# Performance work log

Hardware: AMD Instinct MI355X
Metric: run time of the kernel (lower is better)

## Reference

```python
import math
import jax
import jax.numpy as jnp
from jax import lax

D_MODEL = 1024
BATCH = 8
SEQ = 2048
DEPTH = 4

GRID_W = 64
CTX_LEN = 256
N_MIXERS = 3
D_FF = 4 * D_MODEL
NORM_EPS = 1e-6
ROPE_BASE = 10000.0

A_HEADS = 8
A_DQK = D_MODEL // (2 * A_HEADS)
A_DV = D_MODEL // A_HEADS
A_CHUNK = 128
A_IN = 2 * A_HEADS * A_DQK + A_HEADS * A_DV + D_MODEL + 4 * A_HEADS

SWA_HEADS = 16
SWA_KV_HEADS = 4
SWA_DH = D_MODEL // SWA_HEADS
SWA_GROUP = SWA_HEADS // SWA_KV_HEADS
WINDOW = 128
SWA_BLOCK = WINDOW
SWA_IN = (SWA_HEADS + 2 * SWA_KV_HEADS) * SWA_DH

DIFF_HEADS = 8
DIFF_DH = D_MODEL // (2 * DIFF_HEADS)
DIFF_DV = 2 * DIFF_DH
DIFF_BLOCK = 128
DIFF_IN = 4 * DIFF_HEADS * DIFF_DH + DIFF_HEADS * DIFF_DV

N_MLSTM = (DEPTH + N_MIXERS - 1) // N_MIXERS
N_SWA = (DEPTH + N_MIXERS - 2) // N_MIXERS
N_DIFF = (DEPTH + N_MIXERS - 3) // N_MIXERS


F32 = jnp.float32


def _rms_norm(x, g):
    xf = x.astype(F32)
    y = xf * lax.rsqrt(jnp.mean(xf * xf, axis=-1, keepdims=True) + NORM_EPS)
    return (y * g.astype(F32)).astype(x.dtype)


def _modulate(x, shift, scale):
    return x * (1.0 + scale) + shift


def _sq_relu_mlp(u, w1, w2):
    return jnp.square(jax.nn.relu(u @ w1)) @ w2


def _axial_rope_tables(n_tok, head_dim):
    rows = n_tok // GRID_W
    row = jnp.repeat(jnp.arange(rows, dtype=jnp.int32), GRID_W).astype(F32)
    col = jnp.tile(jnp.arange(GRID_W, dtype=jnp.int32), rows).astype(F32)
    quarter = head_dim // 4
    inv = ROPE_BASE ** (-jnp.arange(quarter, dtype=F32) / quarter)
    ang = jnp.concatenate([row[:, None] * inv, col[:, None] * inv], axis=-1)
    return jnp.cos(ang), jnp.sin(ang)


def _apply_rope(x, cos, sin):
    half = x.shape[-1] // 2
    x1, x2 = x[..., :half], x[..., half:]
    cs = cos[:, None, :].astype(x.dtype)
    sn = sin[:, None, :].astype(x.dtype)
    return jnp.concatenate([x1 * cs - x2 * sn, x1 * sn + x2 * cs], axis=-1)


def _to_chunks(t):
    bsz, n, h = t.shape[:3]
    t = t.reshape((bsz, n // A_CHUNK, A_CHUNK, h) + t.shape[3:])
    return jnp.moveaxis(t, 3, 1)


def _from_chunks(t):
    t = jnp.moveaxis(t, 1, 3)
    return t.reshape((t.shape[0], t.shape[1] * t.shape[2]) + t.shape[3:])


def _mlstm_direction(q, k, v, log_i, log_f, state, need_out):
    k_c, v_c = _to_chunks(k), _to_chunks(v)
    li, lf = _to_chunks(log_i), _to_chunks(log_f)
    b = jnp.cumsum(lf, axis=-1)
    b_last = b[..., -1]
    a = b_last[..., None] - b + li
    g = jnp.max(a, axis=-1)
    w = jnp.exp(a - g[..., None])
    kv = jnp.einsum("bhcs,bhcsd,bhcse->bhcde", w, k_c, v_c)
    kn = jnp.einsum("bhcs,bhcsd->bhcd", w, k_c)

    def step(carry, xs):
        c_st, n_st, m_st = carry
        bl, gj, kvj, knj = xs
        m_new = jnp.maximum(bl + m_st, gj)
        decay = jnp.exp(bl + m_st - m_new)
        inject = jnp.exp(gj - m_new)
        c_new = decay[..., None, None] * c_st + inject[..., None, None] * kvj
        n_new = decay[..., None] * n_st + inject[..., None] * knj
        return (c_new, n_new, m_new), (c_st, n_st, m_st)

    xs = (jnp.moveaxis(b_last, 2, 0), jnp.moveaxis(g, 2, 0), jnp.moveaxis(kv, 2, 0), jnp.moveaxis(kn, 2, 0))
    final, starts = lax.scan(step, state, xs)
    if not need_out:
        return None, final
    c0 = jnp.moveaxis(starts[0], 0, 2)
    n0 = jnp.moveaxis(starts[1], 0, 2)
    m0 = jnp.moveaxis(starts[2], 0, 2)
    q_c = _to_chunks(q)
    L = q_c.shape[-2]
    d = b[..., :, None] - b[..., None, :] + li[..., None, :]
    d = jnp.where(jnp.tril(jnp.ones((L, L), dtype=bool)), d, -jnp.inf)
    inter = b + m0[..., None]
    m_t = jnp.maximum(jnp.max(d, axis=-1), inter)
    wq = jnp.exp(d - m_t[..., None]) * jnp.einsum("bhctd,bhcsd->bhcts", q_c, k_c)
    carry_w = jnp.exp(inter - m_t)
    num = jnp.einsum("bhcts,bhcse->bhcte", wq, v_c) + carry_w[..., None] * jnp.einsum("bhctd,bhcde->bhcte", q_c, c0)
    den = jnp.sum(wq, axis=-1) + carry_w * jnp.einsum("bhctd,bhcd->bhct", q_c, n0)
    h = num / jnp.maximum(jnp.abs(den), jnp.exp(-m_t))[..., None]
    return _from_chunks(h), final


def _mlstm_mixer(u_ctx, u_lat, w_in, gate_b, head_norm, w_out, need_ctx):
    qk = A_HEADS * A_DQK
    vd = A_HEADS * A_DV
    splits = [qk, 2 * qk, 2 * qk + vd, 2 * qk + vd + D_MODEL]

    def project(u):
        bsz, n = u.shape[:2]
        q, k, v, o, gates = jnp.split(u @ w_in, splits, axis=-1)
        q = q.astype(F32).reshape(bsz, n, A_HEADS, A_DQK)
        k = k.astype(F32).reshape(bsz, n, A_HEADS, A_DQK) * (A_DQK ** -0.5)
        v = v.astype(F32).reshape(bsz, n, A_HEADS, A_DV)
        gates = gates.astype(F32).reshape(bsz, n, 4, A_HEADS) + gate_b.astype(F32)
        fwd = (gates[:, :, 0], jax.nn.log_sigmoid(gates[:, :, 1]))
        bwd = (gates[:, :, 2], jax.nn.log_sigmoid(gates[:, :, 3]))
        return q, k, v, o, fwd, bwd

    def flip(t):
        return jnp.flip(t, axis=1)

    cq, ck, cv, co, cf, cb = project(u_ctx)
    lq, lk, lv, lo, lf, lb = project(u_lat)
    bsz = u_lat.shape[0]
    zero = (jnp.zeros((bsz, A_HEADS, A_DQK, A_DV), F32), jnp.zeros((bsz, A_HEADS, A_DQK), F32),
            jnp.zeros((bsz, A_HEADS), F32))
    hcf, st_f = _mlstm_direction(cq, ck, cv, cf[0], cf[1], zero, need_ctx)
    hcb, st_b = _mlstm_direction(flip(cq), flip(ck), flip(cv), flip(cb[0]), flip(cb[1]), zero, need_ctx)
    hlf, _ = _mlstm_direction(lq, lk, lv, lf[0], lf[1], st_f, True)
    hlb, _ = _mlstm_direction(flip(lq), flip(lk), flip(lv), flip(lb[0]), flip(lb[1]), st_b, True)

    def finish(hf, hb, o):
        hs = hf + flip(hb)
        hn = hs * lax.rsqrt(jnp.mean(hs * hs, axis=-1, keepdims=True) + NORM_EPS)
        hn = hn * head_norm.astype(F32).reshape(A_HEADS, A_DV)
        bsz_, n = hs.shape[:2]
        return (hn.reshape(bsz_, n, vd).astype(o.dtype) * jax.nn.sigmoid(o)) @ w_out

    y_lat = finish(hlf, hlb, lo)
    y_ctx = finish(hcf, hcb, co) if need_ctx else None
    return y_lat, y_ctx


def _swa_mixer(u_ctx, u_lat, w_in, sink, w_out, cos, sin, need_ctx):
    scale = SWA_DH ** -0.5
    sink_g = sink.astype(F32).reshape(SWA_KV_HEADS, SWA_GROUP)[:, :, None]

    def project(u):
        bsz, n = u.shape[:2]
        q, k, v = jnp.split(u @ w_in, [SWA_HEADS * SWA_DH, (SWA_HEADS + SWA_KV_HEADS) * SWA_DH], axis=-1)
        return (q.reshape(bsz, n, SWA_HEADS, SWA_DH), k.reshape(bsz, n, SWA_KV_HEADS, SWA_DH),
                v.reshape(bsz, n, SWA_KV_HEADS, SWA_DH))

    cq, ck, cv = project(u_ctx)
    lq, lk, lv = project(u_lat)
    lq = _apply_rope(lq, cos, sin)
    lk = _apply_rope(lk, cos, sin)
    bsz, n_tok = u_lat.shape[:2]
    nb = n_tok // SWA_BLOCK
    kp = jnp.pad(lk, ((0, 0), (SWA_BLOCK, SWA_BLOCK), (0, 0), (0, 0)))
    vp = jnp.pad(lv, ((0, 0), (SWA_BLOCK, SWA_BLOCK), (0, 0), (0, 0)))
    q_blocks = jnp.moveaxis(lq.reshape(bsz, nb, SWA_BLOCK, SWA_KV_HEADS, SWA_GROUP, SWA_DH), 1, 0)
    q_idx = jnp.arange(SWA_BLOCK)[:, None]
    k_idx = jnp.arange(3 * SWA_BLOCK)[None, :]
    rel = k_idx - SWA_BLOCK - q_idx

    def block(args):
        j, qb = args
        kb = lax.dynamic_slice_in_dim(kp, j * SWA_BLOCK, 3 * SWA_BLOCK, axis=1)
        vb = lax.dynamic_slice_in_dim(vp, j * SWA_BLOCK, 3 * SWA_BLOCK, axis=1)
        kpos = j * SWA_BLOCK - SWA_BLOCK + k_idx
        valid = (jnp.abs(rel) <= WINDOW) & (kpos >= 0) & (kpos < n_tok)
        s_lat = jnp.einsum("bqhgd,bkhd->bhgqk", qb, kb).astype(F32) * scale
        s_lat = jnp.where(valid, s_lat, -jnp.inf)
        s_ctx = jnp.einsum("bqhgd,bchd->bhgqc", qb, ck).astype(F32) * scale
        m = jnp.maximum(jnp.maximum(jnp.max(s_lat, -1), jnp.max(s_ctx, -1)), sink_g)
        p_lat = jnp.exp(s_lat - m[..., None])
        p_ctx = jnp.exp(s_ctx - m[..., None])
        den = jnp.sum(p_lat, -1) + jnp.sum(p_ctx, -1) + jnp.exp(sink_g - m)
        o = jnp.einsum("bhgqk,bkhd->bqhgd", p_lat, vb) + jnp.einsum("bhgqc,bchd->bqhgd", p_ctx, cv)
        return o / jnp.moveaxis(den, 3, 1)[..., None]

    o_lat = lax.map(block, (jnp.arange(nb), q_blocks))
    o_lat = jnp.moveaxis(o_lat, 0, 1).reshape(bsz, n_tok, SWA_HEADS * SWA_DH)
    y_lat = o_lat.astype(u_lat.dtype) @ w_out
    if not need_ctx:
        return y_lat, None
    n_ctx = u_ctx.shape[1]
    cqg = cq.reshape(bsz, n_ctx, SWA_KV_HEADS, SWA_GROUP, SWA_DH)
    s = jnp.einsum("bqhgd,bchd->bhgqc", cqg, ck).astype(F32) * scale
    m = jnp.maximum(jnp.max(s, -1), sink_g)
    p = jnp.exp(s - m[..., None])
    den = jnp.sum(p, -1) + jnp.exp(sink_g - m)
    o_ctx = jnp.einsum("bhgqc,bchd->bqhgd", p, cv) / jnp.moveaxis(den, 3, 1)[..., None]
    y_ctx = o_ctx.reshape(bsz, n_ctx, SWA_HEADS * SWA_DH).astype(u_ctx.dtype) @ w_out
    return y_lat, y_ctx


def _diff_mixer(u_ctx, u_lat, w_in, lam_q1, lam_k1, lam_q2, lam_k2, head_norm, w_out, cos, sin,
                layer_idx, need_ctx):
    scale = DIFF_DH ** -0.5
    lam_init = 0.8 - 0.6 * math.exp(-0.3 * layer_idx)
    lam = (jnp.exp(jnp.sum(lam_q1.astype(F32) * lam_k1.astype(F32)))
           - jnp.exp(jnp.sum(lam_q2.astype(F32) * lam_k2.astype(F32))) + lam_init)
    qk = 2 * DIFF_HEADS * DIFF_DH

    def project(u, rope):
        bsz, n = u.shape[:2]
        q, k, v = jnp.split(u @ w_in, [qk, 2 * qk], axis=-1)
        q = q.reshape(bsz, n, 2 * DIFF_HEADS, DIFF_DH)
        k = k.reshape(bsz, n, 2 * DIFF_HEADS, DIFF_DH)
        if rope:
            q = _apply_rope(q, cos, sin)
            k = _apply_rope(k, cos, sin)
        return (q.reshape(bsz, n, DIFF_HEADS, 2, DIFF_DH), k.reshape(bsz, n, DIFF_HEADS, 2, DIFF_DH),
                v.reshape(bsz, n, DIFF_HEADS, DIFF_DV))

    def finish(o, dtype):
        od = o[:, :, :, 0] - lam * o[:, :, :, 1]
# ... rest of the reference not shown
```

## Files before the change

kernel.hip:

```cpp
#include <hip/hip_runtime.h>
#include <hip/hip_cooperative_groups.h>
#include <cstdio>
#include <cstdint>
namespace cg = cooperative_groups;
namespace pg8 {
#define PG8_LAS __attribute__((address_space(3)))
typedef unsigned short bf16_t;
typedef short bf16x8 __attribute__((ext_vector_type(8)));
typedef float f32x4 __attribute__((ext_vector_type(4)));
typedef unsigned u32x4 __attribute__((ext_vector_type(4)));
constexpr int BM = 256, BK = 64, HALF = 128, HTB = HALF * BK * 2  , STAGE_BYTES = 8 * HTB, NXCD = 8, WGM = 8;

__host__ __device__ __forceinline__ int lds_byte(int r, int c) { const int st = (r >> 4) * 2 + (c >> 5), rr = r & 15, cc = c & 31, ob = rr * 64 + cc * 2; return st * 1024 + (ob ^ (((ob >> 9) & 1) << 5)); }
__host__ __device__ __forceinline__ void stage_rc(int b, int& R, int& C) { const int st = b / 1024, sb = b % 1024, swz = sb ^ (((sb >> 9) & 1) << 5); R = (st >> 1) * 16 + swz / 64; C = (st & 1) * 32 + (swz % 64) / 2; }
__host__ __device__ __forceinline__ int perm32(int rho) { const int n = rho >> 4, i = rho & 15; return 8 * (i >> 2) + 4 * n + (i & 3); }

struct Unit { int pm, pn; };
struct Gemm { const bf16_t* A; const bf16_t* Bt; int M, N, K; };

struct StaticOrder {
    int nM, nN, nwg, G, c;
    __host__ __device__ void init(int M, int N, int G_, int c_) { nM = M / BM; nN = N / BM; nwg = nM * nN; G = G_; c = c_; }
    __host__ __device__ bool next(int i, Unit& u) const {
        const long L = (long)i * G + c; if (L >= nwg) return false;
        int wgid = (int)L; { const int q = nwg / NXCD, r = nwg % NXCD, xcd = wgid % NXCD, off = wgid / NXCD; wgid = (xcd < r ? xcd * (q + 1) : r * (q + 1) + (xcd - r) * q) + off; }
        const int nig = WGM * nN, gid = wgid / nig, fm = gid * WGM, gsz = (nM - fm) < WGM ? (nM - fm) : WGM;
        u.pm = fm + ((wgid % nig) % gsz); u.pn = (wgid % nig) / gsz; return true;
    }
    __device__ __forceinline__ void a_ready(const Unit&) const {}
    __device__ __forceinline__ void done(const Unit&) const {}
};

__device__ __forceinline__ unsigned cvt_pk_bf16(float lo, float hi) { unsigned r; asm volatile("v_cvt_pk_bf16_f32 %0, %1, %2" : "=v"(r) : "v"(lo), "v"(hi)); return r; }
template <class Epi, class Sched, bool ALIGN_EPI = false, bool SP2 = false>
__device__ __forceinline__ void gemm_phase(PG8_LAS unsigned char* lds, const Gemm g, const Sched& S, const Epi& E) {
    int tid_o = threadIdx.x; asm volatile("" : "+v"(tid_o)); const int tid = tid_o, wid = __builtin_amdgcn_readfirstlane(tid >> 6), lane = tid & 63, wr = wid >> 2, wc = wid & 3, fr = lane & 15, fq = lane >> 4;
    const int K = g.K, nt = K / BK;
    unsigned voffA[2], voffB[2];
#pragma unroll
    for (int i = 0; i < 2; ++i) { int R, C; stage_rc(tid * 16 + i * 8192, R, C); const int Rb = Epi::PERM ? ((R & ~31) + perm32(R & 31)) : R;
        voffA[i] = (unsigned)(R * K + C) * 2u; voffB[i] = (unsigned)(Rb * K + C) * 2u; }
    const size_t kstep = (size_t)(BK * 2);
    const size_t hstep = (size_t)HALF * K * 2;
    const size_t tstep = 2 * hstep;
    const unsigned ldsw = (unsigned)wid * 1024u;
    const int aoff = lds_byte(wr * 64 + fr, fq * 8), boff = lds_byte(wc * 32 + fr, fq * 8);
#define PG8_SA(b, h) (((b) * 2 + (h)) * HTB)
#define PG8_SB(b, h) ((4 + (b) * 2 + (h)) * HTB)
#define PG8_STAGE(bufoff, gbase, voff) do { _Pragma("unroll") for (int _i = 0; _i < 2; ++_i) \
        __builtin_amdgcn_global_load_lds((const unsigned*)((const char*)(gbase) + (voff)[_i]), (PG8_LAS unsigned*)(lds + (bufoff) + ldsw + _i * 8192), 16, 0, 0); } while (0)
#define PG8_LDA(dst, b, h) do { _Pragma("unroll") for (int m = 0; m < 4; ++m) _Pragma("unroll") for (int k = 0; k < 2; ++k) dst[m][k] = *(const PG8_LAS bf16x8*)(lds + PG8_SA(b, h) + aoff + m * 2048 + k * 1024); } while (0)
#define PG8_LDB(dst, b, h) do { _Pragma("unroll") for (int n = 0; n < 2; ++n) _Pragma("unroll") for (int k = 0; k < 2; ++k) dst[n][k] = *(const PG8_LAS bf16x8*)(lds + PG8_SB(b, h) + boff + n * 2048 + k * 1024); } while (0)
#define PG8_MMA(ai, bj, At, Bt) do { __builtin_amdgcn_s_setprio(1); _Pragma("unroll") for (int m = 0; m < 4; ++m) _Pragma("unroll") for (int n = 0; n < 2; ++n) _Pragma("unroll") for (int k = 0; k < 2; ++k) \
        acc[ai][bj][m][n] = __builtin_amdgcn_mfma_f32_16x16x32_bf16(Bt[n][k], At[m][k], acc[ai][bj][m][n], 0, 0, 0); __builtin_amdgcn_s_setprio(0); } while (0)
#define PG8_WAIT_V(n) asm volatile("s_waitcnt vmcnt(" #n ")" ::: "memory")
#define PG8_WAIT_L(n) asm volatile("s_waitcnt lgkmcnt(" #n ")" ::: "memory")
#define PG8_BAR __builtin_amdgcn_s_barrier()
#define PG8_SCHED __builtin_amdgcn_sched_barrier(0)
    Unit cur, nxt; int ui = 0;
    if (!S.next(0, cur)) return;
    f32x4 acc[2][2][4][2];
#pragma unroll
    for (int a = 0; a < 2; ++a)
#pragma unroll
        for (int b = 0; b < 2; ++b)
#pragma unroll
            for (int m = 0; m < 4; ++m)
#pragma unroll
                for (int n = 0; n < 2; ++n) acc[a][b][m][n] = (f32x4){0.f, 0.f, 0.f, 0.f};
    bf16x8 At[4][2], B0[2][2], B1[2][2];
    const char* cA = (const char*)g.A + (size_t)cur.pm * tstep; const char* cB = (const char*)g.Bt + (size_t)cur.pn * tstep;
    S.a_ready(cur);
    if constexpr (SP2) {
        PG8_STAGE(PG8_SB(0, 0), cB, voffB); PG8_STAGE(PG8_SB(0, 1), cB + hstep, voffB); PG8_STAGE(PG8_SA(0, 0), cA, voffA); PG8_STAGE(PG8_SA(0, 1), cA + hstep, voffA);
        if (wr == 1) PG8_BAR;
        PG8_WAIT_V(2); PG8_BAR;
        PG8_STAGE(PG8_SB(1, 0), cB + kstep, voffB); PG8_STAGE(PG8_SA(1, 0), cA + kstep, voffA); PG8_STAGE(PG8_SB(1, 1), cB + hstep + kstep, voffB);
        PG8_WAIT_V(6); PG8_BAR;
    } else {
        PG8_STAGE(PG8_SB(0, 0), cB, voffB); PG8_STAGE(PG8_SA(0, 0), cA, voffA); PG8_STAGE(PG8_SB(0, 1), cB + hstep, voffB); PG8_STAGE(PG8_SA(0, 1), cA + hstep, voffA);
        if (wr == 1) PG8_BAR;
        PG8_WAIT_V(4); PG8_BAR;
        PG8_STAGE(PG8_SB(1, 0), cB + kstep, voffB); PG8_STAGE(PG8_SA(1, 0), cA + kstep, voffA); PG8_STAGE(PG8_SB(1, 1), cB + hstep + kstep, voffB);
        PG8_WAIT_V(6); PG8_BAR;
    }
    for (;;) {
        const bool has_next = S.next(ui + 1, nxt);
        const char* nA = has_next ? (const char*)g.A + (size_t)nxt.pm * tstep : cA; const char* nB = has_next ? (const char*)g.Bt + (size_t)nxt.pn * tstep : cB;
        for (int t = 0; t < nt; t += 2) {
            const bool last = (t == nt - 2);
            const char* a1 = cA + (size_t)(t + 1) * kstep;
            const char* a2 = last ? nA : cA + (size_t)(t + 2) * kstep; const char* b2 = last ? nB : cB + (size_t)(t + 2) * kstep;
            const char* a3 = a2 + kstep; const char* b3 = b2 + kstep;
            if (last && has_next) S.a_ready(nxt);
            if constexpr (SP2) {
            PG8_LDB(B0, 0, 0); PG8_LDB(B1, 0, 1); PG8_SCHED; PG8_LDA(At, 0, 0); PG8_STAGE(PG8_SA(1, 1), a1 + hstep, voffA);
            PG8_WAIT_V(8); PG8_WAIT_L(0); PG8_BAR; PG8_MMA(0, 0, At, B0); PG8_MMA(0, 1, At, B1); PG8_BAR; PG8_SCHED;
            PG8_LDA(At, 0, 1); PG8_STAGE(PG8_SB(0, 0), b2, voffB); PG8_STAGE(PG8_SB(0, 1), b2 + hstep, voffB); PG8_STAGE(PG8_SA(0, 0), a2, voffA);
            PG8_WAIT_V(8); PG8_WAIT_L(0); PG8_BAR; PG8_MMA(1, 0, At, B0); PG8_MMA(1, 1, At, B1); PG8_BAR; PG8_SCHED;
            PG8_LDB(B0, 1, 0); PG8_LDB(B1, 1, 1); PG8_SCHED; PG8_LDA(At, 1, 0); PG8_STAGE(PG8_SA(0, 1), a2 + hstep, voffA);
            PG8_WAIT_V(8); PG8_WAIT_L(0); PG8_BAR; PG8_MMA(0, 0, At, B0); PG8_MMA(0, 1, At, B1); PG8_BAR; PG8_SCHED;
            PG8_LDA(At, 1, 1); PG8_STAGE(PG8_SB(1, 0), b3, voffB); PG8_STAGE(PG8_SB(1, 1), b3 + hstep, voffB); PG8_STAGE(PG8_SA(1, 0), a3, voffA);
            PG8_WAIT_V(8); PG8_WAIT_L(0); PG8_BAR; PG8_MMA(1, 0, At, B0); PG8_MMA(1, 1, At, B1); PG8_BAR; PG8_SCHED;
            } else {
            PG8_LDB(B0, 0, 0); PG8_SCHED; PG8_LDA(At, 0, 0); PG8_STAGE(PG8_SA(1, 1), a1 + hstep, voffA);
            PG8_WAIT_L(8); PG8_BAR; PG8_WAIT_L(0); PG8_MMA(0, 0, At, B0); PG8_BAR; PG8_SCHED;
            PG8_LDB(B1, 0, 1); PG8_STAGE(PG8_SB(0, 0), b2, voffB);
            PG8_BAR; PG8_WAIT_L(0); PG8_MMA(0, 1, At, B1); PG8_BAR;
            PG8_LDA(At, 0, 1); PG8_STAGE(PG8_SA(0, 0), a2, voffA);
            PG8_BAR; PG8_WAIT_L(0); PG8_MMA(1, 0, At, B0); PG8_BAR; PG8_SCHED;
            PG8_STAGE(PG8_SB(0, 1), b2 + hstep, voffB);
            PG8_WAIT_V(6); PG8_BAR; PG8_MMA(1, 1, At, B1); PG8_BAR;
            PG8_LDB(B0, 1, 0); PG8_SCHED; PG8_LDA(At, 1, 0); PG8_STAGE(PG8_SA(0, 1), a2 + hstep, voffA);
            PG8_WAIT_L(8); PG8_BAR; PG8_WAIT_L(0); PG8_MMA(0, 0, At, B0); PG8_BAR; PG8_SCHED;
            PG8_LDB(B1, 1, 1); PG8_STAGE(PG8_SB(1, 0), b3, voffB);
            PG8_BAR; PG8_WAIT_L(0); PG8_MMA(0, 1, At, B1); PG8_BAR;
            PG8_LDA(At, 1, 1); PG8_STAGE(PG8_SA(1, 0), a3, voffA);
            PG8_BAR; PG8_WAIT_L(0); PG8_MMA(1, 0, At, B0); PG8_BAR; PG8_SCHED;
            PG8_STAGE(PG8_SB(1, 1), b3 + hstep, voffB);
            PG8_WAIT_V(6); PG8_BAR; PG8_MMA(1, 1, At, B1); PG8_BAR;
            }
        }
        if constexpr (ALIGN_EPI) { if (wr == 0) PG8_BAR; }
        if constexpr (!Epi::AFTER_DRAIN) { E(acc, cur, wr, wc, fr, fq); S.done(cur); }
        if (!has_next) break;
#pragma unroll
        for (int a = 0; a < 2; ++a)
#pragma unroll
            for (int b = 0; b < 2; ++b)
#pragma unroll
                for (int m = 0; m < 4; ++m)
#pragma unroll
                    for (int n = 0; n < 2; ++n) acc[a][b][m][n] = (f32x4){0.f, 0.f, 0.f, 0.f};
        cur = nxt; cA = nA; cB = nB; ++ui;
        if constexpr (ALIGN_EPI) { if (wr == 1) PG8_BAR; }
    }
    PG8_WAIT_V(0);
    if constexpr (!ALIGN_EPI) { if (wr == 0) PG8_BAR; }
    PG8_BAR;
    if constexpr (Epi::AFTER_DRAIN) { E.fused(acc, cur, wr, wc, fr, fq, lds, wid, lane); S.done(cur); }
#undef PG8_SA
// ... 76 lines not shown
                    }
                    u32x4 w; w.x = pk2(v0[0], v0[1]); w.y = pk2(v0[2], v0[3]); w.z = pk2(v1[0], v1[1]); w.w = pk2(v1[2], v1[3]);
                    *(u32x4*)(rowp + bj * 128) = w;
                }
            }
    }
};
struct EpiSqRelu {
    static constexpr bool PERM = true, AFTER_DRAIN = false;
    bf16_t* O; int ldc;
    DI void operator()(const f32x4 (&acc)[2][2][4][2], const pg8::Unit& u, int wr, int wc, int fr, int fq) const {
        const int row0 = u.pm * 256 + wr * 64 + fr, col0 = u.pn * 256 + wc * 32 + 8 * fq;
#pragma unroll
        for (int ai = 0; ai < 2; ++ai)
#pragma unroll
            for (int m = 0; m < 4; ++m) {
                bf16_t* rowp = O + (size_t)(row0 + ai * 128 + m * 16) * ldc + col0;
#pragma unroll
                for (int bj = 0; bj < 2; ++bj) {
                    f32x4 v0 = acc[ai][bj][m][0], v1 = acc[ai][bj][m][1];
#pragma unroll
                    for (int e = 0; e < 4; ++e) { float a = fmaxf(v0[e], 0.f), b = fmaxf(v1[e], 0.f); v0[e] = a * a; v1[e] = b * b; }
                    u32x4 w; w.x = pk2(v0[0], v0[1]); w.y = pk2(v0[2], v0[3]); w.z = pk2(v1[0], v1[1]); w.w = pk2(v1[2], v1[3]);
                    *(u32x4*)(rowp + bj * 128) = w;
                }
            }
    }
};
struct EpiResid {
    static constexpr bool PERM = true, AFTER_DRAIN = false;
    float* hlat; float* hctx; const float* gate_base; float gscale;
    DI void operator()(const f32x4 (&acc)[2][2][4][2], const pg8::Unit& u, int wr, int wc, int fr, int fq) const {
        const int idx = u.pm < 64 ? (u.pm >> 3) : 8;
        float* hb = u.pm < 64 ? hlat + (size_t)u.pm * 256 * DM : hctx + (size_t)(u.pm - 64) * 256 * DM;
        const int col0 = u.pn * 256 + wc * 32 + 8 * fq;
        const float* gp = gate_base + idx * 6144 + col0;
        float* rowp0 = hb + (size_t)(wr * 64 + fr) * DM + col0;
#pragma unroll
        for (int bj = 0; bj < 2; ++bj)
#pragma unroll
            for (int n = 0; n < 2; ++n) {
                const f32x4 g = *(const f32x4*)(gp + bj * 128 + 4 * n) * gscale;
#pragma unroll
                for (int ai = 0; ai < 2; ++ai)
#pragma unroll
                    for (int m = 0; m < 4; ++m) {
                        float* p = rowp0 + (size_t)(ai * 128 + m * 16) * DM + bj * 128 + 4 * n;
                        f32x4 h0 = *(f32x4*)p; h0 = h0 + g * acc[ai][bj][m][n]; *(f32x4*)p = h0;
                    }
            }
    }
};

DI void norm_row(const float* hrow, const float* g, const float* shift, const float* scale, bf16_t* orow, int lane) {
    const f32x4* xr = (const f32x4*)hrow + lane;
    f32x4 v[4]; float s = 0.f;
#pragma unroll
    for (int j = 0; j < 4; ++j) { v[j] = xr[64 * j]; s += (v[j][0] * v[j][0] + v[j][1] * v[j][1]) + (v[j][2] * v[j][2] + v[j][3] * v[j][3]); }
    const float rstd = 1.f / sqrtf(wave_sum(s) * (1.f / DM) + EPS);
    u32x2* o8 = (u32x2*)orow + lane;
#pragma unroll
    for (int j = 0; j < 4; ++j) {
        const f32x4 gg = ((const f32x4*)g)[lane + 64 * j];
        f32x4 y = v[j] * rstd * gg;
        if (shift) { const f32x4 sh = ((const f32x4*)shift)[lane + 64 * j], sc = ((const f32x4*)scale)[lane + 64 * j]; y = y * (sc + 1.f) + sh; }
        u32x2 w; w.x = pk2(y[0], y[1]); w.y = pk2(y[2], y[3]); o8[64 * j] = w;
    }
}
struct ConvDesc { const float* W; bf16_t* WT; int K, Nsrc, Ndst, rope_cols, sc_lo, sc_hi; };
DI void conv_item(const ConvDesc& d, LAS float* scr, int item, int lane) {
    const int nblk = d.Ndst / 32, kb = item / nblk, nb = item % nblk, k0 = 64 * kb, n0 = 32 * nb;
    const int q = lane & 31, nd = n0 + q;
    int ns = nd;
    if (nd < d.rope_cols) { const int head = nd >> 6, p = nd & 63; ns = head * 64 + (p >> 1) + 32 * (p & 1); }
    const bool valid = ns < d.Nsrc;
    const float scl = (nd >= d.sc_lo && nd < d.sc_hi) ? 0.125f : 1.f;
    const float* src = d.W + (size_t)k0 * d.Nsrc + (valid ? ns : 0);
#pragma unroll 8
    for (int i = 0; i < 32; ++i) { const int kk = 2 * i + (lane >> 5); const float w = src[(size_t)kk * d.Nsrc]; scr[kk * 33 + q] = valid ? w * scl : 0.f; }
    LDS_WAIT();
    const int c = lane & 7;
#pragma unroll
    for (int j = 0; j < 4; ++j) {
        const int n = (lane >> 3) + 8 * j; const LAS float* s = scr + (8 * c) * 33 + n;
        u32x4 o; o.x = pk2(s[0 * 33], s[1 * 33]); o.y = pk2(s[2 * 33], s[3 * 33]); o.z = pk2(s[4 * 33], s[5 * 33]); o.w = pk2(s[6 * 33], s[7 * 33]);
        *(u32x4*)(d.WT + (size_t)(n0 + n) * d.K + k0 + 8 * c) = o;
    }
    LDS_WAIT();
}
#define XB_TMO      128
#define XB_XCNT(j)  (256  + 64 * (j))
#define XB_XSUB(j)  (1280 + 64 * (j))
#define XB_XGEN(j)  (2304 + 64 * (j))
#define XB_TOP      3328
#define XB_TOPGEN   3392
#define XCD_BAR_WORDS 3456
#define XB_SPIN_CAP (1u << 18)

__device__ __forceinline__ unsigned xb_ld(unsigned* p)              { return __hip_atomic_load(p, __ATOMIC_RELAXED, __HIP_MEMORY_SCOPE_AGENT); }
__device__ __forceinline__ unsigned xb_add(unsigned* p, unsigned v) { return __hip_atomic_fetch_add(p, v, __ATOMIC_RELAXED, __HIP_MEMORY_SCOPE_AGENT); }
__device__ __forceinline__ unsigned xb_xcc_id() { return (unsigned)__builtin_amdgcn_s_getreg((3 << 11) | 20) & 0xFu; }
#define XB_SPIN(cond, bar) do { unsigned _sp = 0; while (cond) { __builtin_amdgcn_s_sleep(1); \
    if ((++_sp & 255u) == 0u) { if (xb_ld(&(bar)[XB_TMO])) break; if (_sp > XB_SPIN_CAP) { atomicAdd(&(bar)[XB_TMO], 1u); break; } } } } while (0)

struct XcdBarrier {
    unsigned* bar; unsigned x;
    volatile __attribute__((address_space(3))) unsigned* st;
};

__device__ __forceinline__ XcdBarrier xcd_barrier_post(unsigned* bar, volatile __attribute__((address_space(3))) unsigned* st) {
    XcdBarrier b; b.bar = bar; b.x = xb_xcc_id(); b.st = st;
    if (threadIdx.x == 0) (void)xb_add(&bar[XB_XCNT(b.x)], 1u);
    return b;
}
__device__ __forceinline__ void xcd_barrier_complete(unsigned* bar, unsigned x, unsigned& nloc, unsigned& nx) {
    const unsigned G = gridDim.x * gridDim.y * gridDim.z;
    unsigned sum, cnt, mine, sp = 0u;
    for (;;) {
// ... 370 lines not shown
    u32x4 w0, w1; w0.x = pk2(y[0], y[1]); w0.y = pk2(y[2], y[3]); w0.z = pk2(y[4], y[5]); w0.w = pk2(y[6], y[7]);
    w1.x = pk2(y[8], y[9]); w1.y = pk2(y[10], y[11]); w1.z = pk2(y[12], y[13]); w1.w = pk2(y[14], y[15]);
    *(u32x4*)(Obuf + (size_t)row * DM + c0) = w0; *(u32x4*)(Obuf + (size_t)row * DM + c0 + 8) = w1;
}
DI void p0_phase(const Params& P, LAS char* lds) {
    int tid_ = threadIdx.x; asm volatile("" : "+v"(tid_)); const int tid = tid_;
    float* mods = (float*)(P.ws + WS_MODS); float* rope = (float*)(P.ws + WS_ROPE); float* hc = (float*)(P.ws + WS_HC);
    const float* c = P.in[1]; const float* cctx = P.in[3]; const float* ada_w = P.in[4]; const float* ada_b = P.in[5];
    { const size_t gt = (size_t)blockIdx.x * NTHREADS + tid, gs = (size_t)gridDim.x * NTHREADS;
      const f32x4* xs = (const f32x4*)P.in[0]; f32x4* xd = (f32x4*)P.out;
      for (size_t i = gt; i < (size_t)MLAT * DM / 4; i += gs) xd[i] = xs[i];
      const f32x4* cs = (const f32x4*)P.in[2]; f32x4* cd = (f32x4*)hc;
      for (size_t i = gt; i < (size_t)MCTX * DM / 4; i += gs) cd[i] = cs[i];
      for (size_t i = gt; i < (size_t)SEQ * 32; i += gs) { const int t = (int)(i >> 5), j = (int)(i & 31);
          const float pos = (float)((j < 16) ? (t >> 6) : (t & 63)); const float inv = powf(10000.0f, -(float)(j & 15) / 16.0f); const float ang = pos * inv;
          rope[2 * i] = cosf(ang); rope[2 * i + 1] = sinf(ang); } }
    LAS float* sc = (LAS float*)lds;
    LAS float* part = sc + 9 * 1024;
    for (int i = tid; i < 9 * 1024; i += NTHREADS) { const int idx = i >> 10, k = i & 1023; const float v = idx < 8 ? c[idx * 1024 + k] : cctx[k]; sc[i] = v / (1.f + expf(-v)); }
    __syncthreads();
    for (int item = blockIdx.x; item < 4 * 48; item += gridDim.x) {
        const int l = item / 48, cb = item % 48, col = tid & 127, kq = tid >> 7;
        const float* W = ada_w + (size_t)l * 1024 * 6144 + cb * 128 + col;
        float acc[9];
#pragma unroll
        for (int i = 0; i < 9; ++i) acc[i] = 0.f;
#pragma unroll 8
        for (int k = kq * 256; k < kq * 256 + 256; ++k) { const float wv = W[(size_t)k * 6144];
#pragma unroll
            for (int i = 0; i < 9; ++i) acc[i] += sc[i * 1024 + k] * wv; }
#pragma unroll
        for (int i = 0; i < 9; ++i) part[(kq * 9 + i) * 128 + col] = acc[i];
        __syncthreads();
        for (int o = tid; o < 9 * 128; o += NTHREADS) { const int i = o >> 7, cc = o & 127;
            const float s = (part[(0 * 9 + i) * 128 + cc] + part[(1 * 9 + i) * 128 + cc]) + (part[(2 * 9 + i) * 128 + cc] + part[(3 * 9 + i) * 128 + cc]) + ada_b[l * 6144 + cb * 128 + cc];
            mods[(size_t)(l * 9 + i) * 6144 + cb * 128 + cc] = s; }
        __syncthreads();
    }
}

__global__ void __launch_bounds__(NTHREADS, 2) mega(Params P) {
    extern __shared__ __attribute__((aligned(16))) unsigned char lds_raw[];
    LAS char* lds = (LAS char*)lds_raw;
    cg::grid_group grid = cg::this_grid();
#define THIN_IDS int tid_ = threadIdx.x; asm volatile("" : "+v"(tid_)); const int lane = tid_ & 63, wave = __builtin_amdgcn_readfirstlane(tid_ >> 6); const int gw = blockIdx.x * 8 + wave, NGW = gridDim.x * 8;
    const int lo = P.ph_lo, hi = P.ph_hi;
    int ph = 0;
#define RUN(k) ((k) >= lo && (k) < hi)
#define SEAM(k) do { if ((k) >= lo && (k) + 1 < hi) { if ((k) == 0) { grid.sync(); bar = xcd_barrier_post((unsigned*)(ws + WS_BARW), (volatile LAS unsigned*)(lds + LDS_BYTES - 64)); } else xcd_barrier(bar); } } while (0)
    unsigned char* ws = P.ws;
    float* mods = (float*)(ws + WS_MODS); const float* rope = (const float*)(ws + WS_ROPE); float* hc = (float*)(ws + WS_HC);
    bf16_t* Win = (bf16_t*)(ws + WS_WIN); bf16_t* Wout = (bf16_t*)(ws + WS_WOUT); bf16_t* W1 = (bf16_t*)(ws + WS_W1); bf16_t* W2 = (bf16_t*)(ws + WS_W2);
    bf16_t* Abuf = (bf16_t*)(ws + WS_ABUF); bf16_t* BIG = (bf16_t*)(ws + WS_BIG); bf16_t* HF = (bf16_t*)(ws + WS_HF); bf16_t* HB = (bf16_t*)(ws + WS_HB);
    float* hlat = P.out;
    XcdBarrier bar; bar.bar = (unsigned*)(ws + WS_BARW); bar.x = 0; bar.st = (volatile LAS unsigned*)(lds + LDS_BYTES - 64);
    if (threadIdx.x < 16) ((volatile LAS unsigned*)(lds + LDS_BYTES - 64))[threadIdx.x] = 0u;
    if (blockIdx.x == 0 && lo == 0) for (int i = threadIdx.x; i < XCD_BAR_WORDS; i += NTHREADS) ((unsigned*)(ws + WS_BARW))[i] = 0u;
    __syncthreads();

    #ifndef REP_P0
#define REP_P0 1
#endif
#ifndef REP_G24
#define REP_G24 1
#endif
#ifndef REP_N1
#define REP_N1 1
#endif
#ifndef REP_N2
#define REP_N2 1
#endif
#ifndef REP_G1
#define REP_G1 1
#endif
#ifndef REP_G3
#define REP_G3 1
#endif
#ifdef EXTRA_SYNCS
    if (hi - lo > 1) for (int q = 0; q < EXTRA_SYNCS; ++q) grid.sync();
#endif
    if (RUN(ph)) for (int rep = 0; rep < REP_P0; ++rep) { p0_phase(P, lds); __syncthreads(); }
    SEAM(ph); ++ph;

#pragma unroll 1
    for (int l = 0; l < DEPTH; ++l) {
        const int kind = l % 3, slot = l / 3;
        const bool need_ctx = l < DEPTH - 1;
        const int Mrows = need_ctx ? MTOT : MLAT;
        const int Nin = kind == 0 ? NIN_A : (kind == 1 ? NIN_B : NIN_C);
        const float* modl = mods + (size_t)l * 9 * 6144;
        if (RUN(ph)) for (int rep = 0; rep < REP_N1; ++rep) {
            THIN_IDS
            LAS float* scr = (LAS float*)(lds + wave * 16384);
            ConvDesc cin, cout, c1, c2;
            if (kind == 0) cin = ConvDesc{P.in[10] + (size_t)slot * 1024 * 3104, Win, 1024, 3104, NIN_A, 0, 512, 1024};
            else if (kind == 1) cin = ConvDesc{P.in[14], Win, 1024, 1536, NIN_B, 1280, 0, 1024};
            else cin = ConvDesc{P.in[17], Win, 1024, 3072, NIN_C, 2048, 0, 1024};
            const float* wo = kind == 0 ? P.in[13] + (size_t)slot * 1024 * 1024 : (kind == 1 ? P.in[16] : P.in[23]);
            cout = ConvDesc{wo, Wout, 1024, 1024, 1024, 0, 0, 0};
            c1 = ConvDesc{P.in[8] + (size_t)l * 1024 * 4096, W1, 1024, 4096, 4096, 0, 0, 0};
            c2 = ConvDesc{P.in[9] + (size_t)l * 4096 * 1024, W2, 4096, 1024, 1024, 0, 0, 0};
            const int n_in = 16 * (Nin / 32), n_out = 16 * 32, n_1 = 16 * 128, n_2 = 64 * 32;
            for (int it = gw; it < n_in + n_out + n_1 + n_2; it += NGW) {
                int rr = it;
                if (rr < n_in) { conv_item(cin, scr, rr, lane); continue; } rr -= n_in;
                if (rr < n_out) { conv_item(cout, scr, rr, lane); continue; } rr -= n_out;
                if (rr < n_1) { conv_item(c1, scr, rr, lane); continue; } rr -= n_1;
                conv_item(c2, scr, rr, lane);
            }
            const float* gn = P.in[6] + l * DM;
            for (int row = gw; row < MTOT; row += NGW) {
                const int idx = row < MLAT ? (row >> 11) : 8;
                const float* hrow = row < MLAT ? hlat + (size_t)row * DM : hc + (size_t)(row - MLAT) * DM;
                norm_row(hrow, gn, modl + idx * 6144 + 0 * 1024, modl + idx * 6144 + 1 * 1024, Abuf + (size_t)row * DM, lane);
            }
        }
        SEAM(ph); ++ph;
        if (RUN(ph)) for (int rep = 0; rep < REP_G1; ++rep) {
            pg8::Gemm g{Abuf, Win, MTOT, Nin, DM}; pg8::StaticOrder S; S.init(MTOT, Nin, gridDim.x, blockIdx.x);
            EpiQKV E{BIG, Nin, kind == 0 ? 0 : (kind == 1 ? 1280 : 2048), rope};
#ifndef DIS_G1
            pg8::gemm_phase<EpiQKV, pg8::StaticOrder, true, true>((LAS unsigned char*)lds, g, S, E);
#endif
        }
        SEAM(ph); ++ph;
        if (RUN(ph)) {
            if (kind == 0) {
#ifndef DIS_ML
                mlstm_scan(lds, BIG, P.in[11] + slot * 32, HF, HB, need_ctx);
#ifdef DBL_ML
                mlstm_scan(lds, BIG, P.in[11] + slot * 32, HF, HB, need_ctx);
#endif
#endif
            } else if (kind == 1) {
#ifndef DIS_SWA
                swa_phase(lds, BIG, Abuf, P.in[15], need_ctx);
#ifdef DBL_SWA
                swa_phase(lds, BIG, Abuf, P.in[15], need_ctx);
#endif
#endif
            }
            else {
                float s1 = 0.f, s2 = 0.f;
                for (int i = 0; i < 64; ++i) { s1 += P.in[18][i] * P.in[19][i]; s2 += P.in[20][i] * P.in[21][i]; }
                const float lam_init = 0.47071301834358416f;
                const float lam = expf(s1) - expf(s2) + lam_init;
#ifndef DIS_DIFF
                diff_phase(lds, BIG, Abuf, P.in[22], lam, 1.f - lam_init, need_ctx);
#ifdef DBL_DIFF
                diff_phase(lds, BIG, Abuf, P.in[22], lam, 1.f - lam_init, need_ctx);
#endif
#endif
            }
        }
        SEAM(ph); ++ph;
        if (kind == 0) {
            if (RUN(ph)) {
                THIN_IDS
                const float* hn = P.in[12] + slot * 1024;
                for (int row = gw; row < Mrows; row += NGW) mlstm_finish_row(HF, HB, BIG, hn, Abuf, row, lane);
            }
            SEAM(ph);
        }
        ++ph;
        if (RUN(ph)) for (int rep = 0; rep < REP_G24; ++rep) {
            pg8::Gemm g{Abuf, Wout, Mrows, DM, DM}; pg8::StaticOrder S; S.init(Mrows, DM, gridDim.x, blockIdx.x);
            EpiResid E{hlat, hc, modl + 2 * 1024, 1.f / REP_G24};
#ifndef DIS_G2
            pg8::gemm_phase<EpiResid, pg8::StaticOrder, true, true>((LAS unsigned char*)lds, g, S, E);
#endif
        }
        SEAM(ph); ++ph;
        if (RUN(ph)) for (int rep = 0; rep < REP_N2; ++rep) {
            THIN_IDS
            const float* gn = P.in[7] + l * DM;
            for (int row = gw; row < Mrows; row += NGW) {
                const int idx = row < MLAT ? (row >> 11) : 8;
                const float* hrow = row < MLAT ? hlat + (size_t)row * DM : hc + (size_t)(row - MLAT) * DM;
                norm_row(hrow, gn, modl + idx * 6144 + 3 * 1024, modl + idx * 6144 + 4 * 1024, Abuf + (size_t)row * DM, lane);
            }
        }
        SEAM(ph); ++ph;
        if (RUN(ph)) for (int rep = 0; rep < REP_G3; ++rep) {
            pg8::Gemm g{Abuf, W1, Mrows, DFF, DM}; pg8::StaticOrder S; S.init(Mrows, DFF, gridDim.x, blockIdx.x);
            EpiSqRelu E{BIG, DFF};
#ifndef DIS_G3
            pg8::gemm_phase<EpiSqRelu, pg8::StaticOrder, true, true>((LAS unsigned char*)lds, g, S, E);
#endif
        }
        SEAM(ph); ++ph;
        if (RUN(ph)) for (int rep = 0; rep < REP_G24; ++rep) {
            pg8::Gemm g{BIG, W2, Mrows, DM, DFF}; pg8::StaticOrder S; S.init(Mrows, DM, gridDim.x, blockIdx.x);
            EpiResid E{hlat, hc, modl + 5 * 1024, 1.f / REP_G24};
#ifndef DIS_G4
            pg8::gemm_phase<EpiResid, pg8::StaticOrder, true, true>((LAS unsigned char*)lds, g, S, E);
#endif
        }
        SEAM(ph); ++ph;
    }
    if (RUN(ph)) {
        THIN_IDS
        for (int row = gw; row < MLAT; row += NGW) {
            float* hrow = hlat + (size_t)row * DM;
            const f32x4* xr = (const f32x4*)hrow + lane;
            f32x4 v[4]; float s = 0.f;
#pragma unroll
            for (int j = 0; j < 4; ++j) { v[j] = xr[64 * j]; s += (v[j][0] * v[j][0] + v[j][1] * v[j][1]) + (v[j][2] * v[j][2] + v[j][3] * v[j][3]); }
            const float rstd = 1.f / sqrtf(wave_sum(s) * (1.f / DM) + EPS);
#pragma unroll
            for (int j = 0; j < 4; ++j) { const f32x4 gg = ((const f32x4*)P.in[24])[lane + 64 * j]; ((f32x4*)hrow)[lane + 64 * j] = v[j] * rstd * gg; }
        }
    }
#undef RUN
#undef SEAM
}
constexpr int N_PHASES = 1 + 8 * DEPTH + 1;

#ifndef MK_MULTI
#define MK_MULTI 0
#endif
extern "C" void kernel_launch(void* const* d_in, const int* in_sizes, int n_in, void* d_out, int out_size, void* d_ws, size_t ws_size, hipStream_t stream) {
    static int grid = 0;
    if (grid == 0) {
        if (n_in != 25 || ws_size < WS_END) { fprintf(stderr, "kernel_launch: unexpected n_in %d / ws_size %zu\n", n_in, ws_size); grid = -1; return; }
        int dev = 0, cus = 0, per_cu = 0;
        hipGetDevice(&dev); hipDeviceGetAttribute(&cus, hipDeviceAttributeMultiprocessorCount, dev);
        if (hipFuncSetAttribute((const void*)mega, hipFuncAttributeMaxDynamicSharedMemorySize, LDS_BYTES) != hipSuccess) { fprintf(stderr, "hipFuncSetAttribute failed\n"); grid = -1; return; }
        if (hipOccupancyMaxActiveBlocksPerMultiprocessor(&per_cu, (const void*)mega, NTHREADS, LDS_BYTES) != hipSuccess || per_cu < 1) { fprintf(stderr, "occupancy query: %d\n", per_cu); per_cu = 1; }
        (void)hipGetLastError();
        grid = cus * (per_cu > 1 ? 1 : per_cu);
    }
    if (grid < 0) return;
    Params p{};
    for (int i = 0; i < 25; ++i) p.in[i] = (const float*)d_in[i];
    p.out = (float*)d_out; p.ws = (unsigned char*)d_ws;
#if MK_MULTI
    for (int k = 0; k < N_PHASES; ++k) { p.ph_lo = k; p.ph_hi = k + 1; hipLaunchKernelGGL(mega, dim3(grid), dim3(NTHREADS), LDS_BYTES, stream, p); }
#else
    p.ph_lo = 0; p.ph_hi = N_PHASES;
    void* args[] = {&p};
    hipError_t e = hipLaunchCooperativeKernel((const void*)mega, dim3(grid), dim3(NTHREADS), args, LDS_BYTES, stream);
    if (e != hipSuccess) fprintf(stderr, "cooperative launch failed: %s (grid %d)\n", hipGetErrorString(e), grid);
#endif
}
```

Baseline: 3.496 ms.

## Split-K the context-row output GEMMs and fold partials into next norm

The context rows (256 per batch slice) of the Wout and W2 GEMMs are split off from the latent GEMM and computed with split-K (4 and 8 ways) into fp32 partial buffers, adding a SplitOrder scheduler and an ldk stride. The partial sums are reduced and gated into hc inside the following norm_row pass. The aim is to fill more workgroups on the small context tail instead of leaving a thin tile row. The cost is extra fp32 partial traffic and reuse of the HF workspace as the partial buffer, which risks aliasing. The diff also moves the EXTRA_SYNCS debug hook.

After: 3.390 ms. 3.0% less time.

```diff
diff --git a/kernel.hip b/kernel.hip
--- a/kernel.hip
+++ b/kernel.hip
@@ -15,8 +15,8 @@
 __host__ __device__ __forceinline__ void stage_rc(int b, int& R, int& C) { const int st = b / 1024, sb = b % 1024, swz = sb ^ (((sb >> 9) & 1) << 5); R = (st >> 1) * 16 + swz / 64; C = (st & 1) * 32 + (swz % 64) / 2; }
 __host__ __device__ __forceinline__ int perm32(int rho) { const int n = rho >> 4, i = rho & 15; return 8 * (i >> 2) + 4 * n + (i & 3); }
 
-struct Unit { int pm, pn; };
-struct Gemm { const bf16_t* A; const bf16_t* Bt; int M, N, K; };
+struct Unit { int pm, pn, pk; };
+struct Gemm { const bf16_t* A; const bf16_t* Bt; int M, N, K, ldk; };
 
 struct StaticOrder {
     int nM, nN, nwg, G, c;
@@ -25,7 +25,18 @@
         const long L = (long)i * G + c; if (L >= nwg) return false;
         int wgid = (int)L; { const int q = nwg / NXCD, r = nwg % NXCD, xcd = wgid % NXCD, off = wgid / NXCD; wgid = (xcd < r ? xcd * (q + 1) : r * (q + 1) + (xcd - r) * q) + off; }
         const int nig = WGM * nN, gid = wgid / nig, fm = gid * WGM, gsz = (nM - fm) < WGM ? (nM - fm) : WGM;
-        u.pm = fm + ((wgid % nig) % gsz); u.pn = (wgid % nig) / gsz; return true;
+        u.pm = fm + ((wgid % nig) % gsz); u.pn = (wgid % nig) / gsz; u.pk = 0; return true;
+    }
+    __device__ __forceinline__ void a_ready(const Unit&) const {}
+    __device__ __forceinline__ void done(const Unit&) const {}
+};
+
+struct SplitOrder {
+    int nM, nN, nS, nwg, G, c;
+    __host__ __device__ void init(int M, int N, int nS_, int G_, int c_) { nM = M / BM; nN = N / BM; nS = nS_; nwg = nM * nN * nS; G = G_; c = c_; }
+    __host__ __device__ bool next(int i, Unit& u) const {
+        const long L = (long)i * G + c; if (L >= nwg) return false;
+        const int w = (int)L; u.pk = w % nS; const int t = w / nS; u.pn = t % nN; u.pm = t / nN; return true;
     }
     __device__ __forceinline__ void a_ready(const Unit&) const {}
     __device__ __forceinline__ void done(const Unit&) const {}
@@ -35,13 +46,13 @@
 template <class Epi, class Sched, bool ALIGN_EPI = false, bool SP2 = false>
 __device__ __forceinline__ void gemm_phase(PG8_LAS unsigned char* lds, const Gemm g, const Sched& S, const Epi& E) {
     int tid_o = threadIdx.x; asm volatile("" : "+v"(tid_o)); const int tid = tid_o, wid = __builtin_amdgcn_readfirstlane(tid >> 6), lane = tid & 63, wr = wid >> 2, wc = wid & 3, fr = lane & 15, fq = lane >> 4;
-    const int K = g.K, nt = K / BK;
+    const int K = g.K, nt = K / BK, LDK = g.ldk;
     unsigned voffA[2], voffB[2];
 #pragma unroll
     for (int i = 0; i < 2; ++i) { int R, C; stage_rc(tid * 16 + i * 8192, R, C); const int Rb = Epi::PERM ? ((R & ~31) + perm32(R & 31)) : R;
-        voffA[i] = (unsigned)(R * K + C) * 2u; voffB[i] = (unsigned)(Rb * K + C) * 2u; }
+        voffA[i] = (unsigned)(R * LDK + C) * 2u; voffB[i] = (unsigned)(Rb * LDK + C) * 2u; }
     const size_t kstep = (size_t)(BK * 2);
-    const size_t hstep = (size_t)HALF * K * 2;
+    const size_t hstep = (size_t)HALF * LDK * 2;
     const size_t tstep = 2 * hstep;
     const unsigned ldsw = (unsigned)wid * 1024u;
     const int aoff = lds_byte(wr * 64 + fr, fq * 8), boff = lds_byte(wc * 32 + fr, fq * 8);
@@ -69,7 +80,7 @@
 #pragma unroll
                 for (int n = 0; n < 2; ++n) acc[a][b][m][n] = (f32x4){0.f, 0.f, 0.f, 0.f};
     bf16x8 At[4][2], B0[2][2], B1[2][2];
-    const char* cA = (const char*)g.A + (size_t)cur.pm * tstep; const char* cB = (const char*)g.Bt + (size_t)cur.pn * tstep;
+    const char* cA = (const char*)g.A + (size_t)cur.pm * tstep + (size_t)cur.pk * K * 2; const char* cB = (const char*)g.Bt + (size_t)cur.pn * tstep + (size_t)cur.pk * K * 2;
     S.a_ready(cur);
     if constexpr (SP2) {
         PG8_STAGE(PG8_SB(0, 0), cB, voffB); PG8_STAGE(PG8_SB(0, 1), cB + hstep, voffB); PG8_STAGE(PG8_SA(0, 0), cA, voffA); PG8_STAGE(PG8_SA(0, 1), cA + hstep, voffA);
@@ -86,7 +97,7 @@
     }
     for (;;) {
         const bool has_next = S.next(ui + 1, nxt);
-        const char* nA = has_next ? (const char*)g.A + (size_t)nxt.pm * tstep : cA; const char* nB = has_next ? (const char*)g.Bt + (size_t)nxt.pn * tstep : cB;
+        const char* nA = has_next ? (const char*)g.A + (size_t)nxt.pm * tstep + (size_t)nxt.pk * K * 2 : cA; const char* nB = has_next ? (const char*)g.Bt + (size_t)nxt.pn * tstep + (size_t)nxt.pk * K * 2 : cB;
         for (int t = 0; t < nt; t += 2) {
             const bool last = (t == nt - 2);
             const char* a1 = cA + (size_t)(t + 1) * kstep;
@@ -269,18 +280,40 @@
     }
 };
 
-DI void norm_row(const float* hrow, const float* g, const float* shift, const float* scale, bf16_t* orow, int lane) {
+struct EpiPartial {
+    static constexpr bool PERM = true, AFTER_DRAIN = false;
+    float* part; int rows;
+    DI void operator()(const f32x4 (&acc)[2][2][4][2], const pg8::Unit& u, int wr, int wc, int fr, int fq) const {
+        float* base = part + ((size_t)u.pk * rows + u.pm * 256 + wr * 64 + fr) * DM + u.pn * 256 + wc * 32 + 8 * fq;
+#pragma unroll
+        for (int ai = 0; ai < 2; ++ai)
+#pragma unroll
+            for (int m = 0; m < 4; ++m)
+#pragma unroll
+                for (int bj = 0; bj < 2; ++bj) { float* p = base + (size_t)(ai * 128 + m * 16) * DM + bj * 128; *(f32x4*)p = acc[ai][bj][m][0]; *(f32x4*)(p + 4) = acc[ai][bj][m][1]; }
+    }
+};
+
+DI void norm_row(float* hrow, const float* g, const float* shift, const float* scale, bf16_t* orow, int lane, const float* part, int nsplit, size_t pstride, const float* pgate) {
     const f32x4* xr = (const f32x4*)hrow + lane;
     f32x4 v[4]; float s = 0.f;
 #pragma unroll
-    for (int j = 0; j < 4; ++j) { v[j] = xr[64 * j]; s += (v[j][0] * v[j][0] + v[j][1] * v[j][1]) + (v[j][2] * v[j][2] + v[j][3] * v[j][3]); }
+    for (int j = 0; j < 4; ++j) v[j] = xr[64 * j];
+    if (part) {
+#pragma unroll
+        for (int j = 0; j < 4; ++j) { f32x4 a = ((const f32x4*)part)[lane + 64 * j];
+            for (int q = 1; q < nsplit; ++q) a = a + ((const f32x4*)(part + q * pstride))[lane + 64 * j];
+            v[j] = v[j] + ((const f32x4*)pgate)[lane + 64 * j] * a; ((f32x4*)hrow)[lane + 64 * j] = v[j]; }
+    }
+#pragma unroll
+    for (int j = 0; j < 4; ++j) s += (v[j][0] * v[j][0] + v[j][1] * v[j][1]) + (v[j][2] * v[j][2] + v[j][3] * v[j][3]);
     const float rstd = 1.f / sqrtf(wave_sum(s) * (1.f / DM) + EPS);
     u32x2* o8 = (u32x2*)orow + lane;
 #pragma unroll
     for (int j = 0; j < 4; ++j) {
         const f32x4 gg = ((const f32x4*)g)[lane + 64 * j];
         f32x4 y = v[j] * rstd * gg;
-        if (shift) { const f32x4 sh = ((const f32x4*)shift)[lane + 64 * j], sc = ((const f32x4*)scale)[lane + 64 * j]; y = y * (sc + 1.f) + sh; }
+        const f32x4 sh = ((const f32x4*)shift)[lane + 64 * j], sc = ((const f32x4*)scale)[lane + 64 * j]; y = y * (sc + 1.f) + sh;
         u32x2 w; w.x = pk2(y[0], y[1]); w.y = pk2(y[2], y[3]); o8[64 * j] = w;
     }
 }
@@ -757,7 +790,7 @@
     float* mods = (float*)(ws + WS_MODS); const float* rope = (const float*)(ws + WS_ROPE); float* hc = (float*)(ws + WS_HC);
     bf16_t* Win = (bf16_t*)(ws + WS_WIN); bf16_t* Wout = (bf16_t*)(ws + WS_WOUT); bf16_t* W1 = (bf16_t*)(ws + WS_W1); bf16_t* W2 = (bf16_t*)(ws + WS_W2);
     bf16_t* Abuf = (bf16_t*)(ws + WS_ABUF); bf16_t* BIG = (bf16_t*)(ws + WS_BIG); bf16_t* HF = (bf16_t*)(ws + WS_HF); bf16_t* HB = (bf16_t*)(ws + WS_HB);
-    float* hlat = P.out;
+    float* hlat = P.out; float* PART = (float*)(ws + WS_HF);
     XcdBarrier bar; bar.bar = (unsigned*)(ws + WS_BARW); bar.x = 0; bar.st = (volatile LAS unsigned*)(lds + LDS_BYTES - 64);
     if (threadIdx.x < 16) ((volatile LAS unsigned*)(lds + LDS_BYTES - 64))[threadIdx.x] = 0u;
     if (blockIdx.x == 0 && lo == 0) for (int i = threadIdx.x; i < XCD_BAR_WORDS; i += NTHREADS) ((unsigned*)(ws + WS_BARW))[i] = 0u;
@@ -781,11 +814,11 @@
 #ifndef REP_G3
 #define REP_G3 1
 #endif
-#ifdef EXTRA_SYNCS
-    if (hi - lo > 1) for (int q = 0; q < EXTRA_SYNCS; ++q) grid.sync();
-#endif
     if (RUN(ph)) for (int rep = 0; rep < REP_P0; ++rep) { p0_phase(P, lds); __syncthreads(); }
     SEAM(ph); ++ph;
+#ifdef EXTRA_SYNCS
+    if (hi - lo > 1) for (int q = 0; q < EXTRA_SYNCS; ++q) xcd_barrier(bar);
+#endif
 
 #pragma unroll 1
     for (int l = 0; l < DEPTH; ++l) {
@@ -816,13 +849,15 @@
             const float* gn = P.in[6] + l * DM;
             for (int row = gw; row < MTOT; row += NGW) {
                 const int idx = row < MLAT ? (row >> 11) : 8;
-                const float* hrow = row < MLAT ? hlat + (size_t)row * DM : hc + (size_t)(row - MLAT) * DM;
-                norm_row(hrow, gn, modl + idx * 6144 + 0 * 1024, modl + idx * 6144 + 1 * 1024, Abuf + (size_t)row * DM, lane);
+                float* hrow = row < MLAT ? hlat + (size_t)row * DM : hc + (size_t)(row - MLAT) * DM;
+                const bool fold = (row >= MLAT) && (l > 0);
+                norm_row(hrow, gn, modl + idx * 6144 + 0 * 1024, modl + idx * 6144 + 1 * 1024, Abuf + (size_t)row * DM, lane,
+                         fold ? PART + (size_t)(row - MLAT) * DM : nullptr, 8, (size_t)MCTX * DM, modl - 9 * 6144 + 8 * 6144 + 5 * 1024);
             }
         }
         SEAM(ph); ++ph;
         if (RUN(ph)) for (int rep = 0; rep < REP_G1; ++rep) {
-            pg8::Gemm g{Abuf, Win, MTOT, Nin, DM}; pg8::StaticOrder S; S.init(MTOT, Nin, gridDim.x, blockIdx.x);
+            pg8::Gemm g{Abuf, Win, MTOT, Nin, DM, DM}; pg8::StaticOrder S; S.init(MTOT, Nin, gridDim.x, blockIdx.x);
             EpiQKV E{BIG, Nin, kind == 0 ? 0 : (kind == 1 ? 1280 : 2048), rope};
 #ifndef DIS_G1
             pg8::gemm_phase<EpiQKV, pg8::StaticOrder, true, true>((LAS unsigned char*)lds, g, S, E);
@@ -869,10 +904,15 @@
         }
         ++ph;
         if (RUN(ph)) for (int rep = 0; rep < REP_G24; ++rep) {
-            pg8::Gemm g{Abuf, Wout, Mrows, DM, DM}; pg8::StaticOrder S; S.init(Mrows, DM, gridDim.x, blockIdx.x);
+            pg8::Gemm g{Abuf, Wout, MLAT, DM, DM, DM}; pg8::StaticOrder S; S.init(MLAT, DM, gridDim.x, blockIdx.x);
             EpiResid E{hlat, hc, modl + 2 * 1024, 1.f / REP_G24};
 #ifndef DIS_G2
             pg8::gemm_phase<EpiResid, pg8::StaticOrder, true, true>((LAS unsigned char*)lds, g, S, E);
+            if (need_ctx) {
+                pg8::Gemm g2{Abuf + (size_t)MLAT * DM, Wout, MCTX, DM, DM / 4, DM}; pg8::SplitOrder S2; S2.init(MCTX, DM, 4, gridDim.x, blockIdx.x);
+                EpiPartial E2{PART, MCTX};
+                pg8::gemm_phase<EpiPartial, pg8::SplitOrder, true, true>((LAS unsigned char*)lds, g2, S2, E2);
+            }
 #endif
         }
         SEAM(ph); ++ph;
@@ -881,13 +921,15 @@
             const float* gn = P.in[7] + l * DM;
             for (int row = gw; row < Mrows; row += NGW) {
                 const int idx = row < MLAT ? (row >> 11) : 8;
-                const float* hrow = row < MLAT ? hlat + (size_t)row * DM : hc + (size_t)(row - MLAT) * DM;
-                norm_row(hrow, gn, modl + idx * 6144 + 3 * 1024, modl + idx * 6144 + 4 * 1024, Abuf + (size_t)row * DM, lane);
+                float* hrow = row < MLAT ? hlat + (size_t)row * DM : hc + (size_t)(row - MLAT) * DM;
+                const bool fold = (row >= MLAT);
+                norm_row(hrow, gn, modl + idx * 6144 + 3 * 1024, modl + idx * 6144 + 4 * 1024, Abuf + (size_t)row * DM, lane,
+                         fold ? PART + (size_t)(row - MLAT) * DM : nullptr, 4, (size_t)MCTX * DM, modl + 8 * 6144 + 2 * 1024);
             }
         }
         SEAM(ph); ++ph;
         if (RUN(ph)) for (int rep = 0; rep < REP_G3; ++rep) {
-            pg8::Gemm g{Abuf, W1, Mrows, DFF, DM}; pg8::StaticOrder S; S.init(Mrows, DFF, gridDim.x, blockIdx.x);
+            pg8::Gemm g{Abuf, W1, Mrows, DFF, DM, DM}; pg8::StaticOrder S; S.init(Mrows, DFF, gridDim.x, blockIdx.x);
             EpiSqRelu E{BIG, DFF};
 #ifndef DIS_G3
             pg8::gemm_phase<EpiSqRelu, pg8::StaticOrder, true, true>((LAS unsigned char*)lds, g, S, E);
@@ -895,10 +937,15 @@
         }
         SEAM(ph); ++ph;
         if (RUN(ph)) for (int rep = 0; rep < REP_G24; ++rep) {
-            pg8::Gemm g{BIG, W2, Mrows, DM, DFF}; pg8::StaticOrder S; S.init(Mrows, DM, gridDim.x, blockIdx.x);
+            pg8::Gemm g{BIG, W2, MLAT, DM, DFF, DFF}; pg8::StaticOrder S; S.init(MLAT, DM, gridDim.x, blockIdx.x);
             EpiResid E{hlat, hc, modl + 5 * 1024, 1.f / REP_G24};
 #ifndef DIS_G4
             pg8::gemm_phase<EpiResid, pg8::StaticOrder, true, true>((LAS unsigned char*)lds, g, S, E);
+            if (need_ctx) {
+                pg8::Gemm g2{BIG + (size_t)MLAT * DFF, W2, MCTX, DM, DFF / 8, DFF}; pg8::SplitOrder S2; S2.init(MCTX, DM, 8, gridDim.x, blockIdx.x);
+                EpiPartial E2{PART, MCTX};
+                pg8::gemm_phase<EpiPartial, pg8::SplitOrder, true, true>((LAS unsigned char*)lds, g2, S2, E2);
+            }
 #endif
         }
         SEAM(ph); ++ph;
```
